# Optimization experiments

Hardware: AMD Instinct MI355X
Metric: run time of the kernel (lower is better)

## Reference

```python
import math
import jax
import jax.numpy as jnp
from jax import lax

D_MODEL = 1024
BATCH = 16
SEQ = 2048
DEPTH = 4

GRID_W = 64
CTX_LEN = 256
HEAD_DIM = 64
DN_HEADS = 4
DN_WIDTH = DN_HEADS * HEAD_DIM
DN_CHUNK = 64
CONV_W = 5
SWA_HEADS = 8
SWA_KV_HEADS = 2
SWA_GROUP = SWA_HEADS // SWA_KV_HEADS
SWA_WIDTH = SWA_HEADS * HEAD_DIM
SWA_KV_WIDTH = SWA_KV_HEADS * HEAD_DIM
WINDOW = 128
SWA_BLOCK = 128
ROPE_BASE = 10000.0
HG_HEADS = 4
HG_WIDTH = HG_HEADS * HEAD_DIM
HG_CHUNK = 64
D_MIX = DN_WIDTH + SWA_WIDTH + HG_WIDTH
D_FF = 4 * D_MODEL
N_MOD = 6
EPS = 1e-6
F32 = jnp.float32
IN_SIZES = (3 * DN_WIDTH, DN_WIDTH, 2 * DN_HEADS, 2 * DN_HEADS,
            SWA_WIDTH, SWA_KV_WIDTH, SWA_KV_WIDTH,
            HG_WIDTH, 2 * HG_WIDTH, HG_WIDTH, HG_WIDTH)
D_IN = 4 * DN_WIDTH + 4 * DN_HEADS + SWA_WIDTH + 2 * SWA_KV_WIDTH + 5 * HG_WIDTH


def rmsnorm(x, gain):
    xf = x.astype(F32)
    y = xf * lax.rsqrt(jnp.mean(xf * xf, axis=-1, keepdims=True) + EPS)
    return (y * gain.astype(F32)).astype(x.dtype)


def modulate(h, shift, scale):
    return h * (1 + scale) + shift


def to_heads(a, n):
    B, T, _ = a.shape
    return a.reshape(B, T, n, -1).transpose(0, 2, 1, 3)


def from_heads(a):
    B, H, T, d = a.shape
    return a.transpose(0, 2, 1, 3).reshape(B, T, H * d)


def l2norm(a):
    a = a.astype(F32)
    return a * lax.rsqrt(jnp.sum(a * a, axis=-1, keepdims=True) + EPS)


def head_norm_gate(o, gain, gate):
    o = o * lax.rsqrt(jnp.mean(o * o, axis=-1, keepdims=True) + EPS) * gain.astype(F32)
    return (from_heads(o) * jax.nn.silu(gate.astype(F32))).astype(gate.dtype)


def centred_conv(a, w):
    pad = CONV_W // 2
    return lax.conv_general_dilated(a, w[:, None, :], (1,), [(pad, pad)],
                                    dimension_numbers=('NWC', 'WIO', 'NWC'),
                                    feature_group_count=a.shape[-1])


def split_in(p):
    out, start = [], 0
    for size in IN_SIZES:
        out.append(p[..., start:start + size])
        start += size
    return out


def flip_t(a, d):
    return jnp.flip(a, axis=2) if d else a


def to_chunks(a, C):
    B, H, T = a.shape[:3]
    return jnp.moveaxis(a.reshape((B, H, T // C, C) + a.shape[3:]), 2, 0)


def from_chunks(a):
    a = jnp.moveaxis(a, 0, 2)
    return a.reshape(a.shape[:2] + (-1,) + a.shape[4:])


def axial_rope_tables(T):
    rows = T // GRID_W
    row = jnp.repeat(jnp.arange(rows), GRID_W).astype(F32)
    col = jnp.tile(jnp.arange(GRID_W), rows).astype(F32)
    half = HEAD_DIM // 2
    inv = ROPE_BASE ** (-jnp.arange(0, half, 2, dtype=F32) / half)
    ang = jnp.concatenate([row[:, None] * inv, col[:, None] * inv], axis=-1)
    return jnp.cos(ang), jnp.sin(ang)


def apply_rope(a, cos, sin):
    a1, a2 = a[..., :HEAD_DIM // 2], a[..., HEAD_DIM // 2:]
    return jnp.concatenate([a1 * cos - a2 * sin, a1 * sin + a2 * cos], axis=-1)


def gated_delta_scan(q, k, v, beta, g, S0):
    C = DN_CHUNK
    tri = jnp.tril(jnp.ones((C, C), bool))
    strict = jnp.tril(jnp.ones((C, C), bool), -1)
    eye = jnp.eye(C, dtype=F32)

    def step(S, blk):
        qi, ki, vi, bi, gi = blk
        gc = jnp.cumsum(gi, axis=-1)
        decay = jnp.exp(jnp.where(tri, gc[..., :, None] - gc[..., None, :], -jnp.inf))
        kb = ki * bi[..., None]
        a = jnp.where(strict, jnp.einsum('bhid,bhjd->bhij', kb, ki) * decay, 0.0) + eye
        rhs = jnp.concatenate([vi * bi[..., None], kb * jnp.exp(gc)[..., None]], axis=-1)
        uw = lax.linalg.triangular_solve(a, rhs, left_side=True, lower=True, unit_diagonal=True)
        u, w = uw[..., :HEAD_DIM], uw[..., HEAD_DIM:]
        v_new = u - jnp.einsum('bhck,bhkv->bhcv', w, S)
        scores = jnp.einsum('bhid,bhjd->bhij', qi, ki) * decay
        o = (jnp.einsum('bhck,bhkv->bhcv', qi * jnp.exp(gc)[..., None], S)
             + jnp.einsum('bhij,bhjv->bhiv', scores, v_new))
        g_last = gc[..., -1:]
        S = (S * jnp.exp(g_last)[..., None]
             + jnp.einsum('bhck,bhcv->bhkv', ki * jnp.exp(g_last - gc)[..., None], v_new))
        return S, o

    S, o = lax.scan(step, S0, tuple(to_chunks(t, C) for t in (q, k, v, beta, g)))
    return from_chunks(o), S


def gla_scan(q, k, v, logf, S0):
    C = HG_CHUNK
    tri = jnp.tril(jnp.ones((C, C), bool))[:, :, None]

    def step(S, blk):
        qi, ki, vi, lfi = blk
        bc = jnp.cumsum(lfi, axis=2)
        decay = jnp.exp(jnp.where(tri, bc[:, :, :, None, :] - bc[:, :, None, :, :], -jnp.inf))
        scores = jnp.einsum('bhik,bhijk,bhjk->bhij', qi, decay, ki)
        o = (jnp.einsum('bhij,bhjv->bhiv', scores, vi)
             + jnp.einsum('bhck,bhkv->bhcv', qi * jnp.exp(bc), S))
        b_last = bc[:, :, -1:, :]
        S = (S * jnp.exp(b_last)[:, :, 0, :, None]
             + jnp.einsum('bhck,bhcv->bhkv', ki * jnp.exp(b_last - bc), vi))
        return S, o

    S, o = lax.scan(step, S0, tuple(to_chunks(t, C) for t in (q, k, v, logf)))
    return from_chunks(o), S


def deltanet_group(p_lat, p_ctx, conv_w, A_log, dt_bias, norm_g, need_ctx):
    def prep(qkv, a, b):
        qkv = jax.nn.silu(centred_conv(qkv, conv_w))
        q, k, v = jnp.split(qkv, 3, axis=-1)
        q = l2norm(to_heads(q, DN_HEADS)) * HEAD_DIM ** -0.5
        k = l2norm(to_heads(k, DN_HEADS))
        v = to_heads(v, DN_HEADS).astype(F32)
        B, T, _ = a.shape
        a = a.reshape(B, T, 2, DN_HEADS).astype(F32)
        g = -jnp.exp(A_log.astype(F32)) * jax.nn.softplus(a + dt_bias.astype(F32))
        beta = jax.nn.sigmoid(b.reshape(B, T, 2, DN_HEADS).astype(F32))
        return q, k, v, g.transpose(2, 0, 3, 1), beta.transpose(2, 0, 3, 1)

    qkv_l, gate_l, a_l, b_l = p_lat
    qkv_c, gate_c, a_c, b_c = p_ctx
    ql, kl, vl, gl, bl = prep(qkv_l, a_l, b_l)
    qc, kc, vc, gc, bc = prep(qkv_c, a_c, b_c)
    B, H = ql.shape[:2]
    o_l = jnp.zeros_like(vl)
    o_c = jnp.zeros_like(vc)
    for d in range(2):
        S0 = jnp.zeros((B, H, HEAD_DIM, HEAD_DIM), F32)
        oc, S_ctx = gated_delta_scan(flip_t(qc, d), flip_t(kc, d), flip_t(vc, d),
                                     flip_t(bc[d], d), flip_t(gc[d], d), S0)
        ol, _ = gated_delta_scan(flip_t(ql, d), flip_t(kl, d), flip_t(vl, d),
                                 flip_t(bl[d], d), flip_t(gl[d], d), S_ctx)
        o_l = o_l + flip_t(ol, d)
        o_c = o_c + flip_t(oc, d)
    y_l = head_norm_gate(o_l, norm_g, gate_l)
    y_c = head_norm_gate(o_c, norm_g, gate_c) if need_ctx else None
    return y_l, y_c


def swa_group(q_l, k_l, v_l, q_c, k_c, v_c, sink, cos, sin, need_ctx):
    B, T, _ = q_l.shape
    L = k_c.shape[1]
    nb, Bk = T // SWA_BLOCK, SWA_BLOCK
    scale = HEAD_DIM ** -0.5
    ql = apply_rope(to_heads(q_l, SWA_HEADS).astype(F32), cos, sin) * scale
    kl = apply_rope(to_heads(k_l, SWA_KV_HEADS).astype(F32), cos, sin)
    vl = to_heads(v_l, SWA_KV_HEADS).astype(F32)
    kc = to_heads(k_c, SWA_KV_HEADS).astype(F32)
    vc = to_heads(v_c, SWA_KV_HEADS).astype(F32)
    sink = sink.astype(F32).reshape(SWA_KV_HEADS, SWA_GROUP)
    qb = ql.reshape(B, SWA_KV_HEADS, SWA_GROUP, nb, Bk, HEAD_DIM)

    def band(a):
        ap = jnp.pad(a, ((0, 0), (0, 0), (Bk, Bk), (0, 0))).reshape(B, SWA_KV_HEADS, nb + 2, Bk, HEAD_DIM)
        return jnp.concatenate([ap[:, :, :-2], ap[:, :, 1:-1], ap[:, :, 2:]], axis=3)

    kb, vb = band(kl), band(vl)
    blk = jnp.arange(nb)[:, None]
    qpos = blk * Bk + jnp.arange(Bk)[None, :]
    kpos = (blk - 1) * Bk + jnp.arange(3 * Bk)[None, :]
    valid = ((jnp.abs(qpos[:, :, None] - kpos[:, None, :]) <= WINDOW)
             & (kpos[:, None, :] >= 0) & (kpos[:, None, :] < T))
    s_loc = jnp.where(valid, jnp.einsum('bhgnqd,bhnkd->bhgnqk', qb, kb), -jnp.inf)
    s_ctx = jnp.einsum('bhgnqd,bhld->bhgnql', qb, kc)
    s_sink = jnp.broadcast_to(sink[None, :, :, None, None, None], s_loc.shape[:-1] + (1,))
    p = jax.nn.softmax(jnp.concatenate([s_loc, s_ctx, s_sink], axis=-1), axis=-1)
    o = (jnp.einsum('bhgnqk,bhnkd->bhgnqd', p[..., :3 * Bk], vb)
         + jnp.einsum('bhgnql,bhld->bhgnqd', p[..., 3 * Bk:3 * Bk + L], vc))
    y_l = from_heads(o.reshape(B, SWA_HEADS, T, HEAD_DIM)).astype(q_l.dtype)
    y_c = None
    if need_ctx:
        qc = (to_heads(q_c, SWA_HEADS).astype(F32) * scale).reshape(B, SWA_KV_HEADS, SWA_GROUP, L, HEAD_DIM)
        s_cc = jnp.einsum('bhgld,bhmd->bhglm', qc, kc)
        s_sk = jnp.broadcast_to(sink[None, :, :, None, None], s_cc.shape[:-1] + (1,))
        pc = jax.nn.softmax(jnp.concatenate([s_cc, s_sk], axis=-1), axis=-1)
        oc = jnp.einsum('bhglm,bhmd->bhgld', pc[..., :L], vc)
        y_c = from_heads(oc.reshape(B, SWA_HEADS, L, HEAD_DIM)).astype(q_c.dtype)
    return y_l, y_c


def hgrn2_group(p_lat, p_ctx, lb, norm_g, need_ctx):
    lbh = lb.astype(F32).reshape(2, HG_HEADS, HEAD_DIM)

    def prep(q, f, i):
        B, T, _ = f.shape
        z = f.reshape(B, T, 2, HG_HEADS, HEAD_DIM).astype(F32)
        logf = jnp.logaddexp(jnp.log(lbh), jnp.log1p(-lbh) + jax.nn.log_sigmoid(z))
        k = (1 - lbh) * jax.nn.sigmoid(-z)
        perm = (2, 0, 3, 1, 4)
        return (to_heads(q, HG_HEADS).astype(F32), to_heads(i, HG_HEADS).astype(F32),
                k.transpose(perm), logf.transpose(perm))

    q_l, f_l, i_l, gate_l = p_lat
    q_c, f_c, i_c, gate_c = p_ctx
    ql, vl, kl, lfl = prep(q_l, f_l, i_l)
    qc, vc, kc, lfc = prep(q_c, f_c, i_c)
    B = ql.shape[0]
    o_l = jnp.zeros_like(vl)
    o_c = jnp.zeros_like(vc)
    for d in range(2):
        S0 = jnp.zeros((B, HG_HEADS, HEAD_DIM, HEAD_DIM), F32)
        oc, S_ctx = gla_scan(flip_t(qc, d), flip_t(kc[d], d), flip_t(vc, d), flip_t(lfc[d], d), S0)
        ol, _ = gla_scan(flip_t(ql, d), flip_t(kl[d], d), flip_t(vl, d), flip_t(lfl[d], d), S_ctx)
        o_l = o_l + flip_t(ol, d)
        o_c = o_c + flip_t(oc, d)
    y_l = head_norm_gate(o_l, norm_g, gate_l)
# ... rest of the reference not shown
```

## Files before the change

### kernel.hip

```cpp
#include <hip/hip_runtime.h>
#include <hip/hip_cooperative_groups.h>
#include <cstdio>
#include <cstdint>
namespace cg = cooperative_groups;

__device__ __forceinline__ int lane_id_fresh() { unsigned m = ~0u; asm volatile("" : "+s"(m)); return (int)__builtin_amdgcn_mbcnt_hi(m, __builtin_amdgcn_mbcnt_lo(m, 0u)); }
namespace pg8 {
#define PG8_LAS __attribute__((address_space(3)))
typedef unsigned short bf16_t;
typedef short bf16x8 __attribute__((ext_vector_type(8)));
typedef float f32x4 __attribute__((ext_vector_type(4)));
typedef unsigned u32x4 __attribute__((ext_vector_type(4)));
constexpr int BM = 256, BK = 64, HALF = 128, HTB = HALF * BK * 2  , STAGE_BYTES = 8 * HTB, NXCD = 8, WGM = 8;

__host__ __device__ __forceinline__ int lds_byte(int r, int c) { const int st = (r >> 4) * 2 + (c >> 5), rr = r & 15, cc = c & 31, ob = rr * 64 + cc * 2; return st * 1024 + (ob ^ (((ob >> 9) & 1) << 5)); }
__host__ __device__ __forceinline__ void stage_rc(int b, int& R, int& C) { const int st = b / 1024, sb = b % 1024, swz = sb ^ (((sb >> 9) & 1) << 5); R = (st >> 1) * 16 + swz / 64; C = (st & 1) * 32 + (swz % 64) / 2; }
__host__ __device__ __forceinline__ int perm32(int rho) { const int n = rho >> 4, i = rho & 15; return 8 * (i >> 2) + 4 * n + (i & 3); }

struct Unit { int pm, pn; };
struct Gemm { const bf16_t* A; const bf16_t* Bt; int M, N, K; };

struct StaticOrder {
    int nM, nN, nwg, G, c;
    __host__ __device__ void init(int M, int N, int G_, int c_) { nM = M / BM; nN = N / BM; nwg = nM * nN; G = G_; c = c_; }
    __host__ __device__ bool next(int i, Unit& u) const {
        const long L = (long)i * G + c; if (L >= nwg) return false;
        int wgid = (int)L; { const int q = nwg / NXCD, r = nwg % NXCD, xcd = wgid % NXCD, off = wgid / NXCD; wgid = (xcd < r ? xcd * (q + 1) : r * (q + 1) + (xcd - r) * q) + off; }
        const int nig = WGM * nN, gid = wgid / nig, fm = gid * WGM, gsz = (nM - fm) < WGM ? (nM - fm) : WGM;
        u.pm = fm + ((wgid % nig) % gsz); u.pn = (wgid % nig) / gsz; return true;
    }
    __device__ __forceinline__ void a_ready(const Unit&) const {}
    __device__ __forceinline__ void done(const Unit&) const {}
};

struct Order2 {
    StaticOrder so; int lat;
    __host__ __device__ void init(int N, int G_, int c_, int lat_) { lat = lat_; so.init(lat_ ? 32768 : 36864, N, G_, c_); }
    __host__ __device__ bool next(int i, Unit& u) const { if (!so.next(i, u)) return false; if (lat) u.pm = (u.pm >> 3) * 9 + 1 + (u.pm & 7); return true; }
    __device__ __forceinline__ void a_ready(const Unit&) const {}
    __device__ __forceinline__ void done(const Unit&) const {}
};
__device__ __forceinline__ unsigned cvt_pk_bf16(float lo, float hi) { unsigned r; asm volatile("v_cvt_pk_bf16_f32 %0, %1, %2" : "=v"(r) : "v"(lo), "v"(hi)); return r; }

template <int ACT  > struct EpiBf16 {
    static constexpr bool PERM = true, AFTER_DRAIN = false;
    bf16_t* O; int ldc;
    __device__ __forceinline__ void operator()(const f32x4 (&acc)[2][2][4][2], const Unit& u, int wr, int wc, int fr, int fq) const {
        const int row0 = u.pm * BM + wr * 64 + fr; const int col0 = u.pn * BM + wc * 32 + 8 * fq;
#pragma unroll
        for (int ai = 0; ai < 2; ++ai)
#pragma unroll
            for (int m = 0; m < 4; ++m) { bf16_t* rowp = O + (size_t)(row0 + ai * HALF + m * 16) * ldc + col0;
#pragma unroll
                for (int bj = 0; bj < 2; ++bj) { f32x4 v0 = acc[ai][bj][m][0], v1 = acc[ai][bj][m][1];
                    if (ACT == 1) {
#pragma unroll
                        for (int e = 0; e < 4; ++e) { float a = fmaxf(v0[e], 0.f), b = fmaxf(v1[e], 0.f); v0[e] = a * a; v1[e] = b * b; } }
                    u32x4 w; w.x = cvt_pk_bf16(v0[0], v0[1]); w.y = cvt_pk_bf16(v0[2], v0[3]); w.z = cvt_pk_bf16(v1[0], v1[1]); w.w = cvt_pk_bf16(v1[2], v1[3]);
                    *(u32x4*)(rowp + bj * HALF) = w; } }
    }
};
struct EpiRes {
    static constexpr bool PERM = false, AFTER_DRAIN = false;
    float* Xl; float* Xc; const float* gates;
    const float* Xl_in; const float* Xc_in;
    __device__ __forceinline__ void operator()(const f32x4 (&acc)[2][2][4][2], const Unit& u, int wr, int wc, int fr, int fq) const {
        const int b = u.pm / 9, tt = u.pm - b * 9;
        const size_t toff = (tt == 0) ? ((size_t)(b * 256) << 10) : ((size_t)(b * 2048 + (tt - 1) * 256) << 10);
        float* base = ((tt == 0) ? Xc : Xl) + toff; const float* base_in = ((tt == 0) ? Xc_in : Xl_in) + toff;
        const float* g = gates + (size_t)((tt == 0) ? 16 : b) * 6144;
        const int col0 = u.pn * BM + wc * 32 + 4 * fq;
        float* rp0 = base + ((size_t)(wr * 64 + fr) << 10) + col0; const float* rq0 = base_in + ((size_t)(wr * 64 + fr) << 10) + col0;
#pragma unroll
        for (int bj = 0; bj < 2; ++bj)
#pragma unroll
            for (int n = 0; n < 2; ++n) { const f32x4 gvv = *(const f32x4*)(g + col0 + bj * HALF + n * 16);
#pragma unroll
                for (int ai = 0; ai < 2; ++ai) {
#pragma unroll
                    for (int m = 0; m < 4; ++m) { const size_t eo = (size_t)(ai * HALF + m * 16) * 1024 + bj * HALF + n * 16; f32x4 xv = *(const f32x4*)(rq0 + eo); xv = xv + gvv * acc[ai][bj][m][n]; *(f32x4*)(rp0 + eo) = xv; }
                    asm volatile("" ::: "memory"); } }
    }
};
template <class Epi, class Sched, bool ALIGN_EPI = false, bool SP2 = false>
__device__ __forceinline__ void gemm_phase(PG8_LAS unsigned char* lds, const Gemm g, const Sched& S, const Epi& E, const int wvs) {
    const int tid = wvs * 64 + lane_id_fresh(); const int wid = __builtin_amdgcn_readfirstlane(tid >> 6), lane = tid & 63, wr = wid >> 2, wc = wid & 3, fr = lane & 15, fq = lane >> 4;
    const int K = g.K, nt = K / BK;
    unsigned voffA[2], voffB[2];
#pragma unroll
    for (int i = 0; i < 2; ++i) { int R, C; stage_rc(tid * 16 + i * 8192, R, C); const int Rb = Epi::PERM ? ((R & ~31) + perm32(R & 31)) : R;
        voffA[i] = (unsigned)(R * K + C) * 2u; voffB[i] = (unsigned)(Rb * K + C) * 2u; }
    const size_t kstep = (size_t)(BK * 2);
    const size_t hstep = (size_t)HALF * K * 2;
    const size_t tstep = 2 * hstep;
    const unsigned ldsw = (unsigned)wid * 1024u;
    const int aoff = lds_byte(wr * 64 + fr, fq * 8), boff = lds_byte(wc * 32 + fr, fq * 8);
#define PG8_SA(b, h) (((b) * 2 + (h)) * HTB)
#define PG8_SB(b, h) ((4 + (b) * 2 + (h)) * HTB)
#define PG8_STAGE(bufoff, gbase, voff) do { _Pragma("unroll") for (int _i = 0; _i < 2; ++_i) \
        __builtin_amdgcn_global_load_lds((const unsigned*)((const char*)(gbase) + (voff)[_i]), (PG8_LAS unsigned*)(lds + (bufoff) + ldsw + _i * 8192), 16, 0, 0); } while (0)
#define PG8_LDA(dst, b, h) do { _Pragma("unroll") for (int m = 0; m < 4; ++m) _Pragma("unroll") for (int k = 0; k < 2; ++k) dst[m][k] = *(const PG8_LAS bf16x8*)(lds + PG8_SA(b, h) + aoff + m * 2048 + k * 1024); } while (0)
#define PG8_LDB(dst, b, h) do { _Pragma("unroll") for (int n = 0; n < 2; ++n) _Pragma("unroll") for (int k = 0; k < 2; ++k) dst[n][k] = *(const PG8_LAS bf16x8*)(lds + PG8_SB(b, h) + boff + n * 2048 + k * 1024); } while (0)
#define PG8_MMA(ai, bj, At, Bt) do { __builtin_amdgcn_s_setprio(1); _Pragma("unroll") for (int m = 0; m < 4; ++m) _Pragma("unroll") for (int n = 0; n < 2; ++n) _Pragma("unroll") for (int k = 0; k < 2; ++k) \
        acc[ai][bj][m][n] = __builtin_amdgcn_mfma_f32_16x16x32_bf16(Bt[n][k], At[m][k], acc[ai][bj][m][n], 0, 0, 0); __builtin_amdgcn_s_setprio(0); } while (0)
#define PG8_WAIT_V(n) asm volatile("s_waitcnt vmcnt(" #n ")" ::: "memory")
#define PG8_WAIT_L(n) asm volatile("s_waitcnt lgkmcnt(" #n ")" ::: "memory")
#define PG8_BAR __builtin_amdgcn_s_barrier()
#define PG8_SCHED __builtin_amdgcn_sched_barrier(0)
    Unit cur, nxt; int ui = 0;
    if (!S.next(0, cur)) return;
    f32x4 acc[2][2][4][2];
#pragma unroll
    for (int a = 0; a < 2; ++a)
#pragma unroll
        for (int b = 0; b < 2; ++b)
#pragma unroll
            for (int m = 0; m < 4; ++m)
#pragma unroll
                for (int n = 0; n < 2; ++n) acc[a][b][m][n] = (f32x4){0.f, 0.f, 0.f, 0.f};
    bf16x8 At[4][2], B0[2][2], B1[2][2];
    const char* cA = (const char*)g.A + (size_t)cur.pm * tstep; const char* cB = (const char*)g.Bt + (size_t)cur.pn * tstep;
    S.a_ready(cur);
    if constexpr (SP2) {
        PG8_STAGE(PG8_SB(0, 0), cB, voffB); PG8_STAGE(PG8_SB(0, 1), cB + hstep, voffB); PG8_STAGE(PG8_SA(0, 0), cA, voffA); PG8_STAGE(PG8_SA(0, 1), cA + hstep, voffA);
        if (wr == 1) PG8_BAR;
        PG8_WAIT_V(2); PG8_BAR;
        PG8_STAGE(PG8_SB(1, 0), cB + kstep, voffB); PG8_STAGE(PG8_SA(1, 0), cA + kstep, voffA); PG8_STAGE(PG8_SB(1, 1), cB + hstep + kstep, voffB);
        PG8_WAIT_V(6); PG8_BAR;
    } else {
        PG8_STAGE(PG8_SB(0, 0), cB, voffB); PG8_STAGE(PG8_SA(0, 0), cA, voffA); PG8_STAGE(PG8_SB(0, 1), cB + hstep, voffB); PG8_STAGE(PG8_SA(0, 1), cA + hstep, voffA);
        if (wr == 1) PG8_BAR;
        PG8_WAIT_V(4); PG8_BAR;
        PG8_STAGE(PG8_SB(1, 0), cB + kstep, voffB); PG8_STAGE(PG8_SA(1, 0), cA + kstep, voffA); PG8_STAGE(PG8_SB(1, 1), cB + hstep + kstep, voffB);
        PG8_WAIT_V(6); PG8_BAR;
    }
    for (;;) {
        const bool has_next = S.next(ui + 1, nxt);
        const char* nA = has_next ? (const char*)g.A + (size_t)nxt.pm * tstep : cA; const char* nB = has_next ? (const char*)g.Bt + (size_t)nxt.pn * tstep : cB;
        for (int t = 0; t < nt; t += 2) {
            const bool last = (t == nt - 2);
            const char* a1 = cA + (size_t)(t + 1) * kstep;
            const char* a2 = last ? nA : cA + (size_t)(t + 2) * kstep; const char* b2 = last ? nB : cB + (size_t)(t + 2) * kstep;
            const char* a3 = a2 + kstep; const char* b3 = b2 + kstep;
            if (last && has_next) S.a_ready(nxt);
            if constexpr (SP2) {
            PG8_LDB(B0, 0, 0); PG8_LDB(B1, 0, 1); PG8_SCHED; PG8_LDA(At, 0, 0); PG8_STAGE(PG8_SA(1, 1), a1 + hstep, voffA);
            PG8_WAIT_V(8); PG8_WAIT_L(0); PG8_BAR; PG8_MMA(0, 0, At, B0); PG8_MMA(0, 1, At, B1); PG8_BAR; PG8_SCHED;
            PG8_LDA(At, 0, 1); PG8_STAGE(PG8_SB(0, 0), b2, voffB); PG8_STAGE(PG8_SB(0, 1), b2 + hstep, voffB); PG8_STAGE(PG8_SA(0, 0), a2, voffA);
            PG8_WAIT_V(8); PG8_WAIT_L(0); PG8_BAR; PG8_MMA(1, 0, At, B0); PG8_MMA(1, 1, At, B1); PG8_BAR; PG8_SCHED;
            PG8_LDB(B0, 1, 0); PG8_LDB(B1, 1, 1); PG8_SCHED; PG8_LDA(At, 1, 0); PG8_STAGE(PG8_SA(0, 1), a2 + hstep, voffA);
            PG8_WAIT_V(8); PG8_WAIT_L(0); PG8_BAR; PG8_MMA(0, 0, At, B0); PG8_MMA(0, 1, At, B1); PG8_BAR; PG8_SCHED;
            PG8_LDA(At, 1, 1); PG8_STAGE(PG8_SB(1, 0), b3, voffB); PG8_STAGE(PG8_SB(1, 1), b3 + hstep, voffB); PG8_STAGE(PG8_SA(1, 0), a3, voffA);
            PG8_WAIT_V(8); PG8_WAIT_L(0); PG8_BAR; PG8_MMA(1, 0, At, B0); PG8_MMA(1, 1, At, B1); PG8_BAR; PG8_SCHED;
            } else {
            PG8_LDB(B0, 0, 0); PG8_SCHED; PG8_LDA(At, 0, 0); PG8_STAGE(PG8_SA(1, 1), a1 + hstep, voffA);
            PG8_WAIT_L(8); PG8_BAR; PG8_WAIT_L(0); PG8_MMA(0, 0, At, B0); PG8_BAR; PG8_SCHED;
            PG8_LDB(B1, 0, 1); PG8_STAGE(PG8_SB(0, 0), b2, voffB);
            PG8_BAR; PG8_WAIT_L(0); PG8_MMA(0, 1, At, B1); PG8_BAR;
            PG8_LDA(At, 0, 1); PG8_STAGE(PG8_SA(0, 0), a2, voffA);
            PG8_BAR; PG8_WAIT_L(0); PG8_MMA(1, 0, At, B0); PG8_BAR; PG8_SCHED;
            PG8_STAGE(PG8_SB(0, 1), b2 + hstep, voffB);
            PG8_WAIT_V(6); PG8_BAR; PG8_MMA(1, 1, At, B1); PG8_BAR;
            PG8_LDB(B0, 1, 0); PG8_SCHED; PG8_LDA(At, 1, 0); PG8_STAGE(PG8_SA(0, 1), a2 + hstep, voffA);
            PG8_WAIT_L(8); PG8_BAR; PG8_WAIT_L(0); PG8_MMA(0, 0, At, B0); PG8_BAR; PG8_SCHED;
            PG8_LDB(B1, 1, 1); PG8_STAGE(PG8_SB(1, 0), b3, voffB);
            PG8_BAR; PG8_WAIT_L(0); PG8_MMA(0, 1, At, B1); PG8_BAR;
            PG8_LDA(At, 1, 1); PG8_STAGE(PG8_SA(1, 0), a3, voffA);
            PG8_BAR; PG8_WAIT_L(0); PG8_MMA(1, 0, At, B0); PG8_BAR; PG8_SCHED;
            PG8_STAGE(PG8_SB(1, 1), b3 + hstep, voffB);
            PG8_WAIT_V(6); PG8_BAR; PG8_MMA(1, 1, At, B1); PG8_BAR;
            }
        }
        if constexpr (ALIGN_EPI) { if (wr == 0) PG8_BAR; }
        if constexpr (!Epi::AFTER_DRAIN) { E(acc, cur, wr, wc, fr, fq); S.done(cur); }
        if (!has_next) break;
#pragma unroll
        for (int a = 0; a < 2; ++a)
#pragma unroll
            for (int b = 0; b < 2; ++b)
#pragma unroll
                for (int m = 0; m < 4; ++m)
#pragma unroll
                    for (int n = 0; n < 2; ++n) acc[a][b][m][n] = (f32x4){0.f, 0.f, 0.f, 0.f};
        cur = nxt; cA = nA; cB = nB; ++ui;
        if constexpr (ALIGN_EPI) { if (wr == 1) PG8_BAR; }
    }
    PG8_WAIT_V(0);
    if constexpr (!ALIGN_EPI) { if (wr == 0) PG8_BAR; }
    PG8_BAR;
    if constexpr (Epi::AFTER_DRAIN) { E.fused(acc, cur, wr, wc, fr, fq, lds, wid, lane); S.done(cur); }
#undef PG8_SA
#undef PG8_SB
#undef PG8_STAGE
#undef PG8_LDA
#undef PG8_LDB
#undef PG8_MMA
#undef PG8_WAIT_V
#undef PG8_WAIT_L
#undef PG8_BAR
#undef PG8_SCHED
}
}

constexpr int D = 1024, BATCH = 16, SEQ = 2048, CTX = 256, DEPTH = 4;
constexpr int TPB = CTX + SEQ;
constexpr int M = BATCH * TPB;
constexpr int DIN = 3088, NP = 3072, DFF = 4096;
constexpr int PC_DNQ = 0, PC_DNG = 768, PC_SQ = 1024, PC_SK = 1536, PC_SV = 1664, PC_HQ = 1792, PC_HF = 2048, PC_HI = 2560, PC_HG = 2816;
constexpr float EPS = 1e-6f;
constexpr size_t MiB = 1u << 20;
constexpr size_t WS_CTL = 0, WS_MODS = 1 * MiB, WS_ROPE = 3 * MiB, WS_LB = 3 * MiB + 512 * 1024, WS_AB = 4 * MiB;
constexpr size_t WS_WIN = 7 * MiB, WS_WOUT = 13 * MiB, WS_W1 = 15 * MiB, WS_W2 = 23 * MiB, WS_XC = 32 * MiB, WS_HY = 48 * MiB, WS_P = 120 * MiB;
constexpr size_t WS_OD = WS_P + 216 * MiB, WS_QKV = WS_P + 288 * MiB, WS_END = WS_QKV + 54 * MiB;
constexpr int LDS_BYTES = 147456;
constexpr int NWAVES = 8, NTHR = 512;

#define LAS __attribute__((address_space(3)))
typedef unsigned short bf16_t;
typedef float f32x4 __attribute__((ext_vector_type(4)));
typedef short bf16x8 __attribute__((ext_vector_type(8)));
typedef short s16x4 __attribute__((ext_vector_type(4)));
typedef unsigned u32x4 __attribute__((ext_vector_type(4)));
typedef unsigned u32x2 __attribute__((ext_vector_type(2)));

struct Params {
    const float *x, *c, *ctx, *c_ctx, *w_ada, *b_ada, *norm1, *norm2, *w_in, *dn_conv, *dn_A_log, *dn_dt_bias, *dn_norm, *swa_sink, *hg_lb, *hg_norm, *w_out, *w_ff1, *w_ff2, *norm_f;
    float* out; unsigned char* ws;
};

__device__ __forceinline__ float bflo(unsigned u) { return __uint_as_float(u << 16); }
__device__ __forceinline__ float bfhi(unsigned u) { return __uint_as_float(u & 0xffff0000u); }
__device__ __forceinline__ unsigned pk2(float lo, float hi) { return pg8::cvt_pk_bf16(lo, hi); }
__device__ __forceinline__ bf16_t bf1(float f) { unsigned u = __float_as_uint(f); u += 0x7fffu + ((u >> 16) & 1u); return (bf16_t)(u >> 16); }
__device__ __forceinline__ float siluf(float v) { return v / (1.f + __expf(-v)); }
__device__ __forceinline__ float sigmf(float v) { return 1.f / (1.f + __expf(-v)); }
__device__ __forceinline__ float wave_sum(float v) {
#pragma unroll
    for (int o = 1; o < 64; o <<= 1) v += __shfl_xor(v, o);
    return v;
}
template <int CTRL> __device__ __forceinline__ float dpp(float x) { return __builtin_bit_cast(float, __builtin_amdgcn_mov_dpp(__builtin_bit_cast(int, x), CTRL, 0xf, 0xf, true)); }
constexpr int XOR1 = 0xB1, XOR2 = 0x4E, XOR7 = 0x141;
__device__ __forceinline__ float sum8(float v) { v += dpp<XOR1>(v); v += dpp<XOR2>(v); v += dpp<XOR7>(v); return v; }
__device__ __forceinline__ float xrow16_max(float x) {
    auto s = __builtin_amdgcn_permlane16_swap(__float_as_uint(x), __float_as_uint(x), false, false);
    x = fmaxf(__uint_as_float(s[0]), __uint_as_float(s[1]));
    auto t = __builtin_amdgcn_permlane32_swap(__float_as_uint(x), __float_as_uint(x), false, false);
    return fmaxf(__uint_as_float(t[0]), __uint_as_float(t[1]));
}
__device__ __forceinline__ float xrow16_sum(float x) {
    auto s = __builtin_amdgcn_permlane16_swap(__float_as_uint(x), __float_as_uint(x), false, false);
    x = __uint_as_float(s[0]) + __uint_as_float(s[1]);
    auto t = __builtin_amdgcn_permlane32_swap(__float_as_uint(x), __float_as_uint(x), false, false);
    return __uint_as_float(t[0]) + __uint_as_float(t[1]);
}
__device__ __forceinline__ const float* xrow_c(const float* Xl, const float* Xc, int r) { const int b = r / TPB, t = r - b * TPB; return t < CTX ? Xc + ((size_t)(b * CTX + t) << 10) : Xl + ((size_t)(b * SEQ + t - CTX) << 10); }
__device__ __forceinline__ int cidx(int r) { const int b = r / TPB, t = r - b * TPB; return t < CTX ? 16 : b; }

__device__ __forceinline__ void phase_prologue(const Params& p, LAS unsigned char* lds, const int wvs) {
    const int tid = wvs * 64 + lane_id_fresh(); const int lane = tid & 63, w = tid >> 6;
    float* mods = (float*)(p.ws + WS_MODS);
    LAS float* sc = (LAS float*)lds;
    LAS float* red = (LAS float*)(lds + 81920);
    for (int idx = tid; idx < 17 * 1024; idx += NTHR) { const int ci = idx >> 10, k = idx & 1023; const float v = ci < 16 ? p.c[ci * 1024 + k] : p.c_ctx[k]; sc[k * 20 + ci] = v / (1.f + expf(-v)); }
    __syncthreads();
    for (int it = blockIdx.x; it < DEPTH * 96; it += gridDim.x) {
// ... 26 lines not shown
          const float inv = expf(-(float)(d & 15) * (9.210340371976184f / 16.f)); const float ang = pos * inv; rc[idx] = cosf(ang); rs[idx] = sinf(ang); } }
    { float* LB = (float*)(p.ws + WS_LB);
      for (int idx = gt; idx < 2 * 256; idx += GT) { const int d = idx >> 8, cc = idx & 255; float v[DEPTH]; float mx = -1e30f;
#pragma unroll
          for (int l = 0; l < DEPTH; ++l) { v[l] = p.hg_lb[(d * DEPTH + l) * 256 + cc]; mx = fmaxf(mx, v[l]); }
          float s = 0.f;
#pragma unroll
          for (int l = 0; l < DEPTH; ++l) { v[l] = expf(v[l] - mx); s += v[l]; }
          float cum = 0.f;
#pragma unroll
          for (int l = 0; l < DEPTH; ++l) { if (l > 0) cum += v[l] / s; LB[(d * DEPTH + l) * 256 + cc] = cum; } } }
}

__device__ __forceinline__ void transpose_item(const float* W, int K, int ldw, int scol0, bf16_t* WT, int n0, int k0, LAS float* scr, int lane) {
#pragma unroll 8
    for (int i = 0; i < 32; ++i) { const int kk = 2 * i + (lane >> 5); scr[kk * 33 + (lane & 31)] = W[(size_t)(k0 + kk) * ldw + scol0 + (lane & 31)]; }
    asm volatile("s_waitcnt lgkmcnt(0)" ::: "memory");
    const int c = lane & 7;
#pragma unroll
    for (int j = 0; j < 4; ++j) { const int n = (lane >> 3) + 8 * j; const LAS float* s = scr + (8 * c) * 33 + n;
        u32x4 o; o.x = pk2(s[0 * 33], s[1 * 33]); o.y = pk2(s[2 * 33], s[3 * 33]); o.z = pk2(s[4 * 33], s[5 * 33]); o.w = pk2(s[6 * 33], s[7 * 33]);
        *(u32x4*)(WT + (size_t)(n0 + n) * K + k0 + 8 * c) = o; }
    asm volatile("s_waitcnt lgkmcnt(0)" ::: "memory");
}

template <bool FIRST> __device__ __forceinline__ void phase_norm(const Params& p, int l, LAS unsigned char* lds, const int wvs) {
    const int tid = wvs * 64 + lane_id_fresh(); const int lane = tid & 63, w = tid >> 6;
    const int gw = blockIdx.x * NWAVES + w, NGW = gridDim.x * NWAVES;
    const float* mods = (const float*)(p.ws + WS_MODS);
    constexpr int WST = 1032;
    LAS bf16_t* wab = (LAS bf16_t*)lds;
    if (FIRST) {
        LAS float* scr = (LAS float*)(lds + 65536 + w * 8704);
        constexpr int I_IN = 16 * 96, I_OUT = 16 * 32, I_1 = 16 * 128, I_2 = 64 * 32;
        for (int it = gw; it < I_IN + I_OUT + I_1 + I_2; it += NGW) {
            int r = it;
            if (r < I_IN) { const int kb = r / 96, nb = r - kb * 96; const int n0 = nb * 32; transpose_item(p.w_in + (size_t)l * D * DIN, D, DIN, n0 + (n0 >= 1024 ? 16 : 0), (bf16_t*)(p.ws + WS_WIN), n0, kb * 64, scr, lane); continue; }
            r -= I_IN;
            if (r < I_OUT) { const int kb = r / 32, nb = r - kb * 32; transpose_item(p.w_out + (size_t)l * D * D, D, D, nb * 32, (bf16_t*)(p.ws + WS_WOUT), nb * 32, kb * 64, scr, lane); continue; }
            r -= I_OUT;
            if (r < I_1) { const int kb = r / 128, nb = r - kb * 128; transpose_item(p.w_ff1 + (size_t)l * D * DFF, D, DFF, nb * 32, (bf16_t*)(p.ws + WS_W1), nb * 32, kb * 64, scr, lane); continue; }
            r -= I_1;
            { const int kb = r / 32, nb = r - kb * 32; transpose_item(p.w_ff2 + (size_t)l * DFF * D, DFF, D, nb * 32, (bf16_t*)(p.ws + WS_W2), nb * 32, kb * 64, scr, lane); }
        }
        const float* wi = p.w_in + (size_t)l * D * DIN + 1024;
        for (int idx = tid; idx < 4096; idx += NTHR) { const int k = idx >> 2, j4 = (idx & 3) * 4; const f32x4 v = *(const f32x4*)(wi + (size_t)k * DIN + j4);
#pragma unroll
            for (int e = 0; e < 4; ++e) wab[(j4 + e) * WST + k] = bf1(v[e]); }
        __syncthreads();
    }
    const float* nw = (FIRST ? p.norm1 : p.norm2) + l * D;
    bf16_t* H = (bf16_t*)(p.ws + WS_HY);
    float* AB = (float*)(p.ws + WS_AB);
    const float* Xc = (const float*)(p.ws + WS_XC);
    int nrows = 0;
    for (int r = gw; r < M; r += NGW) {
        ++nrows;
        if (!FIRST && l == DEPTH - 1 && (r % TPB) < CTX) continue;
        const f32x4* xr = (const f32x4*)((FIRST && l == 0) ? xrow_c(p.x, p.ctx, r) : xrow_c(p.out, Xc, r)) + lane;
        f32x4 v[4]; float ss = 0.f;
#pragma unroll
        for (int j = 0; j < 4; ++j) { v[j] = xr[64 * j]; ss += (v[j][0] * v[j][0] + v[j][1] * v[j][1]) + (v[j][2] * v[j][2] + v[j][3] * v[j][3]); }
        const float rstd = rsqrtf(wave_sum(ss) * (1.f / D) + EPS);
        const float* md = mods + ((size_t)l * 17 + cidx(r)) * 6144 + (FIRST ? 0 : 3 * 1024);
        u32x2* hp = (u32x2*)(H + (size_t)r * D) + lane;
#pragma unroll
        for (int j = 0; j < 4; ++j) { const int k = 4 * (lane + 64 * j);
            const f32x4 g = *(const f32x4*)(nw + k), sh = *(const f32x4*)(md + k), sl = *(const f32x4*)(md + 1024 + k);
            f32x4 h;
#pragma unroll
            for (int e = 0; e < 4; ++e) h[e] = (v[j][e] * rstd * g[e]) * (1.f + sl[e]) + sh[e];
            u32x2 o2; o2.x = pk2(h[0], h[1]); o2.y = pk2(h[2], h[3]); hp[64 * j] = o2;
        }
    }
    if (FIRST) {
        asm volatile("s_waitcnt vmcnt(0)" ::: "memory");
        const int fr = lane & 15, fq = lane >> 4;
        for (int b0 = 0; b0 < nrows; b0 += 16) {
            const int kr = b0 + fr; const bool ok = kr < nrows; const bf16_t* hp = H + (size_t)(gw + (ok ? kr : 0) * NGW) * D + fq * 8;
            f32x4 c = (f32x4){0.f, 0.f, 0.f, 0.f};
#pragma unroll 8
            for (int ks = 0; ks < 32; ++ks) { u32x4 av = *(const u32x4*)(hp + ks * 32); if (!ok) av = (u32x4){0u, 0u, 0u, 0u};
                const bf16x8 bv = *(const LAS bf16x8*)(wab + fr * WST + ks * 32 + fq * 8);
                c = __builtin_amdgcn_mfma_f32_16x16x32_bf16(__builtin_bit_cast(bf16x8, av), bv, c, 0, 0, 0); }
#pragma unroll
            for (int j = 0; j < 4; ++j) { const int k2 = b0 + fq * 4 + j; if (k2 < nrows) AB[(size_t)(gw + k2 * NGW) * 16 + fr] = c[j]; }
        }
    }
}

constexpr int SST = 68;
constexpr int HST = 72;
__device__ __forceinline__ bf16x8 ldA_perm(const LAS bf16_t* base, int row, int s, int fq) {
    const LAS bf16_t* ap = base + row * HST + s * 32 + fq * 4; const u32x2 lo = *(const LAS u32x2*)ap, hi = *(const LAS u32x2*)(ap + 16);
    u32x4 av; av[0] = lo[0]; av[1] = lo[1]; av[2] = hi[0]; av[3] = hi[1]; return __builtin_bit_cast(bf16x8, av);
}
__device__ __forceinline__ bf16x8 packB(const f32x4& a, const f32x4& b) {
    u32x4 pb; pb[0] = bf1(a[0]) | ((unsigned)bf1(a[1]) << 16); pb[1] = bf1(a[2]) | ((unsigned)bf1(a[3]) << 16); pb[2] = bf1(b[0]) | ((unsigned)bf1(b[1]) << 16); pb[3] = bf1(b[2]) | ((unsigned)bf1(b[3]) << 16);
    return __builtin_bit_cast(bf16x8, pb);
}
__device__ __forceinline__ void phase_dnprep(const Params& p, int l, LAS unsigned char* lds, const int wvs) {
    const int tid = wvs * 64 + lane_id_fresh();
    constexpr int RST = 200;
    LAS float* qs = (LAS float*)lds; LAS float* ks = qs + 64 * SST; LAS float* vs = ks + 64 * SST; LAS bf16_t* RAW = (LAS bf16_t*)(vs + 64 * SST);
    const bf16_t* P = (const bf16_t*)(p.ws + WS_P);
    bf16_t* QKV = (bf16_t*)(p.ws + WS_QKV);
    const float* cw = p.dn_conv + (size_t)l * 5 * 768;
    const int c4 = tid % 48, tg = tid / 48;
    LAS float* cdst = ((c4 >> 4) == 0 ? qs : ((c4 >> 4) == 1 ? ks : vs)) + (c4 & 15) * 4;
    for (int it = blockIdx.x; it < BATCH * 36 * 4; it += gridDim.x) {
        const int h = it & 3, bc = it >> 2, b = bc / 36, nc = bc - b * 36;
        const int base = b * TPB + nc * 64, lo = b * TPB + (nc < 4 ? 0 : CTX), hi = b * TPB + (nc < 4 ? CTX : TPB);
        float wc[5][4];
        { const int ch = c4 * 4, pcol = (ch >> 6) * 256 + h * 64 + (ch & 63);
#pragma unroll
// ... 445 lines not shown
__device__ __forceinline__ void xcd_barrier(const XcdBarrier& b, const int wvs) {
    asm volatile("s_waitcnt vmcnt(0)" ::: "memory");
    __syncthreads();
    if (wvs == 0 && lane_id_fresh() == 0) {
        unsigned* bar = b.bar;
        __builtin_amdgcn_s_waitcnt(0);
        unsigned nloc = b.st[0], nx = b.st[1];
        if (nloc == 0u) { xcd_barrier_complete(bar, b.x, nloc, nx); b.st[0] = nloc; b.st[1] = nx; }
        const unsigned old = xb_add(&bar[XB_XSUB(b.x)], 1u);
        const unsigned gen = old / nloc;
        if (old + 1u == (gen + 1u) * nloc) {
            __builtin_amdgcn_fence(__ATOMIC_RELEASE, "agent");
            asm volatile("s_waitcnt vmcnt(0)" ::: "memory");
            const unsigned og = xb_add(&bar[XB_TOP], 1u);
            const unsigned tg = og / nx;
            if (og + 1u == (tg + 1u) * nx) xb_add(&bar[XB_TOPGEN], 1u);
            else XB_SPIN(xb_ld(&bar[XB_TOPGEN]) == tg, bar);
            __builtin_amdgcn_fence(__ATOMIC_ACQUIRE, "agent");
            xb_add(&bar[XB_XGEN(b.x)], 1u);
            asm volatile("s_waitcnt vmcnt(0)" ::: "memory");
        } else {
            XB_SPIN(xb_ld(&bar[XB_XGEN(b.x)]) == gen, bar);
            __builtin_amdgcn_fence(__ATOMIC_ACQUIRE, "agent");
            asm volatile("s_waitcnt vmcnt(0)" ::: "memory");
        }
    }
    __syncthreads();
}

__device__ __forceinline__ void gsync(cg::grid_group& grid) {
    asm volatile("s_waitcnt vmcnt(0) lgkmcnt(0)" ::: "memory");
    grid.sync();
    __builtin_amdgcn_fence(__ATOMIC_ACQUIRE, "agent");
    asm volatile("s_waitcnt vmcnt(0)" ::: "memory");
}
__global__ void __launch_bounds__(NTHR, 2) fwd_megakernel(Params p) {
    extern __shared__ __attribute__((aligned(16))) unsigned char lds_raw[];
    LAS unsigned char* lds = (LAS unsigned char*)lds_raw;
    cg::grid_group grid = cg::this_grid();
    const int G = gridDim.x, c = blockIdx.x;
    const int wvs = __builtin_amdgcn_readfirstlane((int)(threadIdx.x >> 6));
    { volatile LAS unsigned* st0 = (volatile LAS unsigned*)(lds + 143360 + 64); if (threadIdx.x < 2) st0[threadIdx.x] = 0u; }
    __syncthreads();
    const XcdBarrier xbar = xcd_barrier_post((unsigned*)(p.ws + WS_CTL) + 4096, (volatile LAS unsigned*)(lds + 143360 + 64));
    phase_prologue(p, lds, wvs);
    gsync(grid);
    const float* mods = (const float*)(p.ws + WS_MODS);
    float* Xc = (float*)(p.ws + WS_XC);
    bf16_t* HY = (bf16_t*)(p.ws + WS_HY); bf16_t* PB = (bf16_t*)(p.ws + WS_P);
    for (int l = 0; l < DEPTH; ++l) {
        const int lastl = (l == DEPTH - 1) ? 1 : 0;
        phase_norm<true>(p, l, lds, wvs);
        xcd_barrier(xbar, wvs);
        { pg8::Gemm g{HY, (const bf16_t*)(p.ws + WS_WIN), M, NP, D}; pg8::StaticOrder S; S.init(M, NP, G, c); pg8::EpiBf16<0> E{PB, NP};
          pg8::gemm_phase<pg8::EpiBf16<0>, pg8::StaticOrder, true, true>(lds, g, S, E, wvs); }
        xcd_barrier(xbar, wvs);
        phase_dnprep(p, l, lds, wvs);
        xcd_barrier(xbar, wvs);
        phase_mixers(p, l, lds, wvs);
        xcd_barrier(xbar, wvs);
        phase_finalize(p, l, wvs);
        xcd_barrier(xbar, wvs);
        { pg8::Gemm g{HY, (const bf16_t*)(p.ws + WS_WOUT), M, D, D}; pg8::Order2 S; S.init(D, G, c, lastl); pg8::EpiRes E{p.out, Xc, mods + ((size_t)l * 17 * 6 + 2) * 1024, l == 0 ? p.x : (const float*)p.out, l == 0 ? p.ctx : (const float*)Xc};
          pg8::gemm_phase<pg8::EpiRes, pg8::Order2, true, true>(lds, g, S, E, wvs); }
        xcd_barrier(xbar, wvs);
        phase_norm<false>(p, l, lds, wvs);
        xcd_barrier(xbar, wvs);
        { pg8::Gemm g{HY, (const bf16_t*)(p.ws + WS_W1), M, DFF, D}; pg8::Order2 S; S.init(DFF, G, c, lastl); pg8::EpiBf16<1> E{PB, DFF};
          pg8::gemm_phase<pg8::EpiBf16<1>, pg8::Order2, true, true>(lds, g, S, E, wvs); }
        xcd_barrier(xbar, wvs);
        { pg8::Gemm g{PB, (const bf16_t*)(p.ws + WS_W2), M, D, DFF}; pg8::Order2 S; S.init(D, G, c, lastl); pg8::EpiRes E{p.out, Xc, mods + ((size_t)l * 17 * 6 + 5) * 1024, (const float*)p.out, (const float*)Xc};
          pg8::gemm_phase<pg8::EpiRes, pg8::Order2, true, true>(lds, g, S, E, wvs); }
        xcd_barrier(xbar, wvs);
    }
    phase_final(p, wvs);
}

extern "C" void kernel_launch(void* const* d_in, const int* in_sizes, int n_in, void* d_out, int out_size, void* d_ws, size_t ws_size, hipStream_t stream) {
    static int grid = 0;
    if (grid == 0) {
        if (n_in != 20 || ws_size < WS_END) { fprintf(stderr, "kernel_launch: need 20 inputs and >= %zu bytes of workspace (got %d, %zu)\n", (size_t)WS_END, n_in, ws_size); grid = -1; return; }
        int dev = 0, cus = 0, per_cu = 0;
        hipGetDevice(&dev); hipDeviceGetAttribute(&cus, hipDeviceAttributeMultiprocessorCount, dev);
        if (hipFuncSetAttribute((const void*)fwd_megakernel, hipFuncAttributeMaxDynamicSharedMemorySize, LDS_BYTES) != hipSuccess) { fprintf(stderr, "kernel_launch: hipFuncSetAttribute failed\n"); grid = -1; return; }
        if (hipOccupancyMaxActiveBlocksPerMultiprocessor(&per_cu, (const void*)fwd_megakernel, NTHR, LDS_BYTES) != hipSuccess || per_cu < 1) { fprintf(stderr, "kernel_launch: occupancy query says %d blocks/CU\n", per_cu); per_cu = 1; }
        (void)hipGetLastError();
        grid = cus;
    }
    if (grid < 0) return;
    hipMemsetAsync((char*)d_ws + WS_CTL, 0, 65536, stream);
    Params p{};
    const float** pp = (const float**)&p;
    for (int i = 0; i < 20; ++i) pp[i] = (const float*)d_in[i];
    p.out = (float*)d_out; p.ws = (unsigned char*)d_ws;
    void* args[] = {&p};
    hipError_t e = hipLaunchCooperativeKernel((const void*)fwd_megakernel, dim3(grid), dim3(NTHR), args, LDS_BYTES, stream);
    if (e != hipSuccess) fprintf(stderr, "cooperative launch failed: %s (grid %d)\n", hipGetErrorString(e), grid);
}
```

Measured before the change: 6.470 ms.

## Split-K the context-row tiles of output and FF2 GEMMs into partial sums

The output-projection and FF2 GEMMs now cover only latent rows with the normal schedule. The context-row tiles are computed separately as a 4-way split-K into fp32 partial buffers, giving 256 smaller work units. The following norm phase sums the four partials, applies the gated residual and writes Xc before normalising. This is meant to balance load across CUs when the 9-tiles-per-batch layout leaves a tail. In exchange it adds extra fp32 partial traffic and a larger workspace.

```diff
diff --git a/kernel.hip b/kernel.hip
--- a/kernel.hip
+++ b/kernel.hip
@@ -17,8 +17,8 @@
 __host__ __device__ __forceinline__ void stage_rc(int b, int& R, int& C) { const int st = b / 1024, sb = b % 1024, swz = sb ^ (((sb >> 9) & 1) << 5); R = (st >> 1) * 16 + swz / 64; C = (st & 1) * 32 + (swz % 64) / 2; }
 __host__ __device__ __forceinline__ int perm32(int rho) { const int n = rho >> 4, i = rho & 15; return 8 * (i >> 2) + 4 * n + (i & 3); }
 
-struct Unit { int pm, pn; };
-struct Gemm { const bf16_t* A; const bf16_t* Bt; int M, N, K; };
+struct Unit { int pm, pn, ks; };
+struct Gemm { const bf16_t* A; const bf16_t* Bt; int M, N, K, ldk; };
 
 struct StaticOrder {
     int nM, nN, nwg, G, c;
@@ -27,7 +27,7 @@
         const long L = (long)i * G + c; if (L >= nwg) return false;
         int wgid = (int)L; { const int q = nwg / NXCD, r = nwg % NXCD, xcd = wgid % NXCD, off = wgid / NXCD; wgid = (xcd < r ? xcd * (q + 1) : r * (q + 1) + (xcd - r) * q) + off; }
         const int nig = WGM * nN, gid = wgid / nig, fm = gid * WGM, gsz = (nM - fm) < WGM ? (nM - fm) : WGM;
-        u.pm = fm + ((wgid % nig) % gsz); u.pn = (wgid % nig) / gsz; return true;
+        u.pm = fm + ((wgid % nig) % gsz); u.pn = (wgid % nig) / gsz; u.ks = 0; return true;
     }
     __device__ __forceinline__ void a_ready(const Unit&) const {}
     __device__ __forceinline__ void done(const Unit&) const {}
@@ -37,6 +37,13 @@
     StaticOrder so; int lat;
     __host__ __device__ void init(int N, int G_, int c_, int lat_) { lat = lat_; so.init(lat_ ? 32768 : 36864, N, G_, c_); }
     __host__ __device__ bool next(int i, Unit& u) const { if (!so.next(i, u)) return false; if (lat) u.pm = (u.pm >> 3) * 9 + 1 + (u.pm & 7); return true; }
+    __device__ __forceinline__ void a_ready(const Unit&) const {}
+    __device__ __forceinline__ void done(const Unit&) const {}
+};
+struct CtxSplitOrder {
+    int G, c;
+    __host__ __device__ void init(int G_, int c_) { G = G_; c = c_; }
+    __host__ __device__ bool next(int i, Unit& u) const { const long L = (long)i * G + c; if (L >= 256) return false; u.ks = (int)L & 3; u.pn = ((int)L >> 2) & 3; u.pm = ((int)L >> 4) * 9; return true; }
     __device__ __forceinline__ void a_ready(const Unit&) const {}
     __device__ __forceinline__ void done(const Unit&) const {}
 };
@@ -82,10 +89,25 @@
                     asm volatile("" ::: "memory"); } }
     }
 };
+struct EpiPart {
+    static constexpr bool PERM = false, AFTER_DRAIN = false;
+    float* part;
+    __device__ __forceinline__ void operator()(const f32x4 (&acc)[2][2][4][2], const Unit& u, int wr, int wc, int fr, int fq) const {
+        float* rp0 = part + (((size_t)u.ks * 4096 + (size_t)(u.pm / 9) * 256 + wr * 64 + fr) << 10) + u.pn * BM + wc * 32 + 4 * fq;
+#pragma unroll
+        for (int ai = 0; ai < 2; ++ai)
+#pragma unroll
+            for (int m = 0; m < 4; ++m)
+#pragma unroll
+                for (int bj = 0; bj < 2; ++bj)
+#pragma unroll
+                    for (int n = 0; n < 2; ++n) *(f32x4*)(rp0 + (size_t)(ai * HALF + m * 16) * 1024 + bj * HALF + n * 16) = acc[ai][bj][m][n];
+    }
+};
 template <class Epi, class Sched, bool ALIGN_EPI = false, bool SP2 = false>
 __device__ __forceinline__ void gemm_phase(PG8_LAS unsigned char* lds, const Gemm g, const Sched& S, const Epi& E, const int wvs) {
     const int tid = wvs * 64 + lane_id_fresh(); const int wid = __builtin_amdgcn_readfirstlane(tid >> 6), lane = tid & 63, wr = wid >> 2, wc = wid & 3, fr = lane & 15, fq = lane >> 4;
-    const int K = g.K, nt = K / BK;
+    const int K = g.ldk, nt = g.K / BK; const size_t sstep = (size_t)g.K * 2;
     unsigned voffA[2], voffB[2];
 #pragma unroll
     for (int i = 0; i < 2; ++i) { int R, C; stage_rc(tid * 16 + i * 8192, R, C); const int Rb = Epi::PERM ? ((R & ~31) + perm32(R & 31)) : R;
@@ -119,7 +141,7 @@
 #pragma unroll
                 for (int n = 0; n < 2; ++n) acc[a][b][m][n] = (f32x4){0.f, 0.f, 0.f, 0.f};
     bf16x8 At[4][2], B0[2][2], B1[2][2];
-    const char* cA = (const char*)g.A + (size_t)cur.pm * tstep; const char* cB = (const char*)g.Bt + (size_t)cur.pn * tstep;
+    const char* cA = (const char*)g.A + (size_t)cur.pm * tstep + (size_t)cur.ks * sstep; const char* cB = (const char*)g.Bt + (size_t)cur.pn * tstep + (size_t)cur.ks * sstep;
     S.a_ready(cur);
     if constexpr (SP2) {
         PG8_STAGE(PG8_SB(0, 0), cB, voffB); PG8_STAGE(PG8_SB(0, 1), cB + hstep, voffB); PG8_STAGE(PG8_SA(0, 0), cA, voffA); PG8_STAGE(PG8_SA(0, 1), cA + hstep, voffA);
@@ -136,7 +158,7 @@
     }
     for (;;) {
         const bool has_next = S.next(ui + 1, nxt);
-        const char* nA = has_next ? (const char*)g.A + (size_t)nxt.pm * tstep : cA; const char* nB = has_next ? (const char*)g.Bt + (size_t)nxt.pn * tstep : cB;
+        const char* nA = has_next ? (const char*)g.A + (size_t)nxt.pm * tstep + (size_t)nxt.ks * sstep : cA; const char* nB = has_next ? (const char*)g.Bt + (size_t)nxt.pn * tstep + (size_t)nxt.ks * sstep : cB;
         for (int t = 0; t < nt; t += 2) {
             const bool last = (t == nt - 2);
             const char* a1 = cA + (size_t)(t + 1) * kstep;
@@ -211,7 +233,7 @@
 constexpr size_t MiB = 1u << 20;
 constexpr size_t WS_CTL = 0, WS_MODS = 1 * MiB, WS_ROPE = 3 * MiB, WS_LB = 3 * MiB + 512 * 1024, WS_AB = 4 * MiB;
 constexpr size_t WS_WIN = 7 * MiB, WS_WOUT = 13 * MiB, WS_W1 = 15 * MiB, WS_W2 = 23 * MiB, WS_XC = 32 * MiB, WS_HY = 48 * MiB, WS_P = 120 * MiB;
-constexpr size_t WS_OD = WS_P + 216 * MiB, WS_QKV = WS_P + 288 * MiB, WS_END = WS_QKV + 54 * MiB;
+constexpr size_t WS_OD = WS_P + 216 * MiB, WS_QKV = WS_P + 288 * MiB, WS_END = WS_QKV + 64 * MiB;
 constexpr int LDS_BYTES = 147456;
 constexpr int NWAVES = 8, NTHR = 512;
 
@@ -344,15 +366,30 @@
     const float* nw = (FIRST ? p.norm1 : p.norm2) + l * D;
     bf16_t* H = (bf16_t*)(p.ws + WS_HY);
     float* AB = (float*)(p.ws + WS_AB);
-    const float* Xc = (const float*)(p.ws + WS_XC);
+    float* Xc = (float*)(p.ws + WS_XC);
+    const float* part = (const float*)(p.ws + WS_QKV);
+    const bool fix = FIRST ? (l > 0) : (l < DEPTH - 1);
+    const float* fgate = mods + ((size_t)(FIRST ? (l > 0 ? l - 1 : 0) : l) * 17 + 16) * 6144 + (FIRST ? 5 : 2) * 1024;
     int nrows = 0;
     for (int r = gw; r < M; r += NGW) {
         ++nrows;
         if (!FIRST && l == DEPTH - 1 && (r % TPB) < CTX) continue;
         const f32x4* xr = (const f32x4*)((FIRST && l == 0) ? xrow_c(p.x, p.ctx, r) : xrow_c(p.out, Xc, r)) + lane;
         f32x4 v[4]; float ss = 0.f;
-#pragma unroll
-        for (int j = 0; j < 4; ++j) { v[j] = xr[64 * j]; ss += (v[j][0] * v[j][0] + v[j][1] * v[j][1]) + (v[j][2] * v[j][2] + v[j][3] * v[j][3]); }
+        const int rb = r / TPB, rt = r - rb * TPB;
+        if (fix && rt < CTX) {
+            const f32x4* xin = (const f32x4*)((!FIRST && l == 0) ? p.ctx + ((size_t)(rb * CTX + rt) << 10) : Xc + ((size_t)(rb * CTX + rt) << 10)) + lane;
+            const f32x4* pr = (const f32x4*)(part + ((size_t)(rb * CTX + rt) << 10)) + lane; f32x4* xo = (f32x4*)(Xc + ((size_t)(rb * CTX + rt) << 10)) + lane;
+#pragma unroll
+            for (int j = 0; j < 4; ++j) { const f32x4 gq = *(const f32x4*)(fgate + 4 * (lane + 64 * j));
+                const f32x4 s4 = (pr[64 * j] + pr[64 * j + 1048576]) + (pr[64 * j + 2 * 1048576] + pr[64 * j + 3 * 1048576]);
+                v[j] = xin[64 * j] + gq * s4; xo[64 * j] = v[j]; }
+        } else {
+#pragma unroll
+            for (int j = 0; j < 4; ++j) v[j] = xr[64 * j];
+        }
+#pragma unroll
+        for (int j = 0; j < 4; ++j) ss += (v[j][0] * v[j][0] + v[j][1] * v[j][1]) + (v[j][2] * v[j][2] + v[j][3] * v[j][3]);
         const float rstd = rsqrtf(wave_sum(ss) * (1.f / D) + EPS);
         const float* md = mods + ((size_t)l * 17 + cidx(r)) * 6144 + (FIRST ? 0 : 3 * 1024);
         u32x2* hp = (u32x2*)(H + (size_t)r * D) + lane;
@@ -904,7 +941,7 @@
         const int lastl = (l == DEPTH - 1) ? 1 : 0;
         phase_norm<true>(p, l, lds, wvs);
         xcd_barrier(xbar, wvs);
-        { pg8::Gemm g{HY, (const bf16_t*)(p.ws + WS_WIN), M, NP, D}; pg8::StaticOrder S; S.init(M, NP, G, c); pg8::EpiBf16<0> E{PB, NP};
+        { pg8::Gemm g{HY, (const bf16_t*)(p.ws + WS_WIN), M, NP, D, D}; pg8::StaticOrder S; S.init(M, NP, G, c); pg8::EpiBf16<0> E{PB, NP};
           pg8::gemm_phase<pg8::EpiBf16<0>, pg8::StaticOrder, true, true>(lds, g, S, E, wvs); }
         xcd_barrier(xbar, wvs);
         phase_dnprep(p, l, lds, wvs);
@@ -913,16 +950,20 @@
         xcd_barrier(xbar, wvs);
         phase_finalize(p, l, wvs);
         xcd_barrier(xbar, wvs);
-        { pg8::Gemm g{HY, (const bf16_t*)(p.ws + WS_WOUT), M, D, D}; pg8::Order2 S; S.init(D, G, c, lastl); pg8::EpiRes E{p.out, Xc, mods + ((size_t)l * 17 * 6 + 2) * 1024, l == 0 ? p.x : (const float*)p.out, l == 0 ? p.ctx : (const float*)Xc};
+        { pg8::Gemm g{HY, (const bf16_t*)(p.ws + WS_WOUT), M, D, D, D}; pg8::Order2 S; S.init(D, G, c, 1); pg8::EpiRes E{p.out, Xc, mods + ((size_t)l * 17 * 6 + 2) * 1024, l == 0 ? p.x : (const float*)p.out, l == 0 ? p.ctx : (const float*)Xc};
           pg8::gemm_phase<pg8::EpiRes, pg8::Order2, true, true>(lds, g, S, E, wvs); }
+        if (!lastl) { pg8::Gemm g{HY, (const bf16_t*)(p.ws + WS_WOUT), M, D, D / 4, D}; pg8::CtxSplitOrder S; S.init(G, c); pg8::EpiPart E{(float*)(p.ws + WS_QKV)};
+          pg8::gemm_phase<pg8::EpiPart, pg8::CtxSplitOrder, false, true>(lds, g, S, E, wvs); }
         xcd_barrier(xbar, wvs);
         phase_norm<false>(p, l, lds, wvs);
         xcd_barrier(xbar, wvs);
-        { pg8::Gemm g{HY, (const bf16_t*)(p.ws + WS_W1), M, DFF, D}; pg8::Order2 S; S.init(DFF, G, c, lastl); pg8::EpiBf16<1> E{PB, DFF};
+        { pg8::Gemm g{HY, (const bf16_t*)(p.ws + WS_W1), M, DFF, D, D}; pg8::Order2 S; S.init(DFF, G, c, lastl); pg8::EpiBf16<1> E{PB, DFF};
           pg8::gemm_phase<pg8::EpiBf16<1>, pg8::Order2, true, true>(lds, g, S, E, wvs); }
         xcd_barrier(xbar, wvs);
-        { pg8::Gemm g{PB, (const bf16_t*)(p.ws + WS_W2), M, D, DFF}; pg8::Order2 S; S.init(D, G, c, lastl); pg8::EpiRes E{p.out, Xc, mods + ((size_t)l * 17 * 6 + 5) * 1024, (const float*)p.out, (const float*)Xc};
+        { pg8::Gemm g{PB, (const bf16_t*)(p.ws + WS_W2), M, D, DFF, DFF}; pg8::Order2 S; S.init(D, G, c, 1); pg8::EpiRes E{p.out, Xc, mods + ((size_t)l * 17 * 6 + 5) * 1024, (const float*)p.out, (const float*)Xc};
           pg8::gemm_phase<pg8::EpiRes, pg8::Order2, true, true>(lds, g, S, E, wvs); }
+        if (!lastl) { pg8::Gemm g{PB, (const bf16_t*)(p.ws + WS_W2), M, D, DFF / 4, DFF}; pg8::CtxSplitOrder S; S.init(G, c); pg8::EpiPart E{(float*)(p.ws + WS_QKV)};
+          pg8::gemm_phase<pg8::EpiPart, pg8::CtxSplitOrder, false, true>(lds, g, S, E, wvs); }
         xcd_barrier(xbar, wvs);
     }
     phase_final(p, wvs);
```

Result: faster. 6.325 ms (-2.2%).
